# Kernel tuning notes

Hardware: AMD Instinct MI355X
Metric: run time of the kernel (lower is better)

## Reference

```python
import jax, jax.numpy as jnp
from jax import lax

D_MODEL = 1024
BATCH = 4
SEQ = 8192
DEPTH = 1
DEC_BATCH = 128
DEC_SEQ = 8
PAST_LEN = 16384

HEAD_DIM = 64
D_ATTN = D_MODEL // 2
D_RWKV = D_MODEL - D_ATTN
N_HEADS = D_ATTN // HEAD_DIM
N_KV_HEADS = 2
GQA_GROUP = N_HEADS // N_KV_HEADS
D_KV = N_KV_HEADS * HEAD_DIM
WINDOW = 128
BLOCK = 128
ROPE_THETA = 10000.0
RWKV_HEADS = D_RWKV // HEAD_DIM
D_DECAY_LORA = 32
D_A_LORA = 32
D_GATE_LORA = 96
D_SHIFT = 3 * D_RWKV + D_DECAY_LORA + D_A_LORA + D_GATE_LORA
D_IN = D_ATTN + 2 * D_KV + D_SHIFT
D_FF = 2816
CONV_W = 3
RMS_EPS = 1e-6
GN_EPS = 64e-5
NEG_INF = -1e30


def _rms_norm(x, g):
    xf = x.astype(jnp.float32)
    y = xf * lax.rsqrt(jnp.mean(xf * xf, axis=-1, keepdims=True) + RMS_EPS)
    return (y * g.astype(jnp.float32)).astype(x.dtype)


def _rope(x, pos):
    half = HEAD_DIM // 2
    inv = ROPE_THETA ** (-jnp.arange(half, dtype=jnp.float32) / half)
    ang = pos.astype(jnp.float32)[:, None] * inv[None, :]
    cos = jnp.cos(ang)[None, :, None, :]
    sin = jnp.sin(ang)[None, :, None, :]
    xf = x.astype(jnp.float32)
    x1, x2 = xf[..., :half], xf[..., half:]
    return jnp.concatenate([x1 * cos - x2 * sin, x2 * cos + x1 * sin], axis=-1).astype(x.dtype)


def _attend_with_sinks(q, k, v, mask, sinks):
    s = jnp.einsum('...qkgd,...skd->...kgqs', q, k,
                   preferred_element_type=jnp.float32) * (HEAD_DIM ** -0.5)
    s = jnp.where(mask[..., None, None, :, :], s, NEG_INF)
    sink = sinks.astype(jnp.float32)[:, :, None, None]
    m = jnp.maximum(jnp.max(s, axis=-1, keepdims=True), sink)
    p = jnp.exp(s - m)
    p = (p / (jnp.sum(p, axis=-1, keepdims=True) + jnp.exp(sink - m))).astype(v.dtype)
    return jnp.einsum('...kgqs,...skd->...qkgd', p, v)


def _attn_prompt(q, k, v, sinks):
    B, T = q.shape[:2]
    nb = T // BLOCK
    qb = q.reshape(B, nb, BLOCK, N_KV_HEADS, GQA_GROUP, HEAD_DIM)
    kb = k.reshape(B, nb, BLOCK, N_KV_HEADS, HEAD_DIM)
    vb = v.reshape(B, nb, BLOCK, N_KV_HEADS, HEAD_DIM)
    pad = ((0, 0), (1, 0), (0, 0), (0, 0), (0, 0))
    kcat = jnp.concatenate([jnp.pad(kb, pad)[:, :-1], kb], axis=2)
    vcat = jnp.concatenate([jnp.pad(vb, pad)[:, :-1], vb], axis=2)
    qi = jnp.arange(BLOCK)[:, None]
    sj = jnp.arange(2 * BLOCK)[None, :]
    dist = qi + BLOCK - sj
    band = (dist >= 0) & (dist <= WINDOW)
    valid = (jnp.arange(nb)[:, None, None] > 0) | (sj >= BLOCK)[None]
    mask = band[None] & valid
    sk = sinks.reshape(N_KV_HEADS, GQA_GROUP)
    o = _attend_with_sinks(qb, kcat, vcat, mask, sk)
    return o.reshape(B, T, D_ATTN)


def _attn_sample(q, k, v, ck, cv, sinks):
    Bd, L = q.shape[:2]
    kcat = jnp.concatenate([ck, k], axis=1)
    vcat = jnp.concatenate([cv, v], axis=1)
    qi = jnp.arange(L)[:, None]
    sj = jnp.arange(WINDOW + L)[None, :]
    dist = qi + WINDOW - sj
    mask = (dist >= 0) & (dist <= WINDOW)
    sk = sinks.reshape(N_KV_HEADS, GQA_GROUP)
    o = _attend_with_sinks(q.reshape(Bd, L, N_KV_HEADS, GQA_GROUP, HEAD_DIM), kcat, vcat, mask, sk)
    return o.reshape(Bd, L, D_ATTN), kcat[:, -WINDOW:], vcat[:, -WINDOW:]


def _rwkv7(h, shift_prev, s0, mu, w0, w_decay_up, a0, w_a_up, w_g_up, k_k, k_a, r_k, gn_w, gn_b):
    B, T, _ = h.shape
    f32 = jnp.float32
    hprev = jnp.concatenate([shift_prev[:, None, :], h[:, :-1]], axis=1)
    hs = h + (hprev - h) * mu
    cuts = [D_RWKV, 2 * D_RWKV, 3 * D_RWKV, 3 * D_RWKV + D_DECAY_LORA,
            3 * D_RWKV + D_DECAY_LORA + D_A_LORA]
    r, k, v, wd, ad, gd = jnp.split(hs, cuts, axis=-1)
    w = -jax.nn.softplus(-(w0 + jnp.tanh(wd) @ w_decay_up)) - 0.5
    decay = jnp.exp(-jnp.exp(w.astype(f32)))
    a = jax.nn.sigmoid(a0 + ad @ w_a_up)
    g = jax.nn.sigmoid(gd) @ w_g_up
    heads = lambda t: t.astype(f32).reshape(B, T, RWKV_HEADS, HEAD_DIM)
    kk = heads(k * k_k)
    kk = kk * lax.rsqrt(jnp.maximum(jnp.sum(kk * kk, axis=-1, keepdims=True), 1e-24))
    k = k * (1.0 + (a - 1.0) * k_a)
    r_h, k_h, v_h, a_h, w_h = heads(r), heads(k), heads(v), heads(a), heads(decay)
    xs = tuple(jnp.moveaxis(t, 1, 0) for t in (r_h, w_h, k_h, v_h, kk, a_h))

    def step(S, inp):
        r_t, w_t, k_t, v_t, kk_t, a_t = inp
        sa = jnp.einsum('bhij,bhj->bhi', S, kk_t)
        S = (S * w_t[:, :, None, :] - sa[..., None] * (kk_t * a_t)[:, :, None, :]
             + v_t[..., None] * k_t[:, :, None, :])
        return S, jnp.einsum('bhij,bhj->bhi', S, r_t)

    S_T, ys = lax.scan(step, s0.astype(f32), xs)
    y = jnp.moveaxis(ys, 0, 1)
    mean = jnp.mean(y, axis=-1, keepdims=True)
    var = jnp.mean(jnp.square(y - mean), axis=-1, keepdims=True)
    y = ((y - mean) * lax.rsqrt(var + GN_EPS)).reshape(B, T, D_RWKV) * gn_w + gn_b
    bonus = jnp.sum(r_h * k_h * r_k.astype(f32), axis=-1, keepdims=True) * v_h
    y = (y + bonus.reshape(B, T, D_RWKV)) * g
    return y.astype(h.dtype), h[:, -1], S_T.astype(s0.dtype)


def _conv_ffn(x, conv_prev, w_ffn_in, conv_w, conv_b, w_ffn_out):
    T = x.shape[1]
    gu = x @ w_ffn_in
    z, u = gu[..., :D_FF], gu[..., D_FF:]
    zp = jnp.concatenate([conv_prev, z], axis=1)
    zc = conv_b + conv_w[0] * zp[:, 0:T]
    for j in range(1, CONV_W):
        zc = zc + conv_w[j] * zp[:, j:j + T]
    hid = jax.nn.silu(zc) * u
    return hid @ w_ffn_out, zp[:, -(CONV_W - 1):]


def _layer(x, pos, ck, cv, shift_prev, s0, conv_prev,
           g_pre_mix, w_in, attn_sinks, mu_shift, w0, w_decay_up, a0, w_a_up, w_g_up,
           k_k, k_a, r_k, gn_w, gn_b, w_out, g_post_mix, g_pre_ffn, w_ffn_in, conv_w,
           conv_b, w_ffn_out, g_post_ffn):
    B, T, _ = x.shape
    hn = _rms_norm(x, g_pre_mix)
    proj = hn @ w_in
    q = proj[..., :D_ATTN].reshape(B, T, N_HEADS, HEAD_DIM)
    k = proj[..., D_ATTN:D_ATTN + D_KV].reshape(B, T, N_KV_HEADS, HEAD_DIM)
    v = proj[..., D_ATTN + D_KV:D_ATTN + 2 * D_KV].reshape(B, T, N_KV_HEADS, HEAD_DIM)
    h_rw = proj[..., D_ATTN + 2 * D_KV:]
    q = _rope(q, pos)
    k = _rope(k, pos)
    if ck is None:
        o_attn = _attn_prompt(q, k, v, attn_sinks)
        new_k, new_v = k[:, -WINDOW:], v[:, -WINDOW:]
    else:
        o_attn, new_k, new_v = _attn_sample(q, k, v, ck, cv, attn_sinks)
    o_rw, new_shift, new_S = _rwkv7(h_rw, shift_prev, s0, mu_shift, w0, w_decay_up, a0,
                                    w_a_up, w_g_up, k_k, k_a, r_k, gn_w, gn_b)
    mix = jnp.concatenate([o_attn, o_rw], axis=-1) @ w_out
    x = x + _rms_norm(mix, g_post_mix)
    f, new_conv = _conv_ffn(_rms_norm(x, g_pre_ffn), conv_prev, w_ffn_in, conv_w, conv_b, w_ffn_out)
    x = x + _rms_norm(f, g_post_ffn)
    return x, (new_k, new_v, new_shift, new_S, new_conv)


def setup_inputs(seed: int = 0) -> dict:
    key = jax.random.key(seed)
    ks = jax.random.split(key, 32)
    nrm = lambda i, shape, s: jax.random.normal(ks[i], shape, jnp.float32) * s
    unif = lambda i, shape, lo, hi: jax.random.uniform(ks[i], shape, jnp.float32, lo, hi)
    L = DEPTH
    return {
        "x_prompt": nrm(0, (BATCH, SEQ, D_MODEL), 1.0),
        "x_sample": nrm(1, (DEC_BATCH, DEC_SEQ, D_MODEL), 1.0),
        "cache_k_win": nrm(2, (L, DEC_BATCH, WINDOW, N_KV_HEADS, HEAD_DIM), 1.0),
        "cache_v_win": nrm(3, (L, DEC_BATCH, WINDOW, N_KV_HEADS, HEAD_DIM), 1.0),
        "state_shift": nrm(4, (L, DEC_BATCH, D_SHIFT), 1.0),
        "state_wkv": nrm(5, (L, DEC_BATCH, RWKV_HEADS, HEAD_DIM, HEAD_DIM), 0.3),
        "state_conv": nrm(6, (L, DEC_BATCH, CONV_W - 1, D_FF), 1.0),
        "g_pre_mix": 1.0 + nrm(7, (L, D_MODEL), 0.05),
        "w_in": nrm(8, (L, D_MODEL, D_IN), D_MODEL ** -0.5),
        "attn_sinks": nrm(9, (L, N_HEADS), 0.5),
        "mu_shift": unif(10, (L, D_SHIFT), 0.0, 1.0),
        "w0": unif(11, (L, D_RWKV), -1.5, 1.5),
        "w_decay_up": nrm(12, (L, D_DECAY_LORA, D_RWKV), 0.1),
        "a0": nrm(13, (L, D_RWKV), 0.1),
        "w_a_up": nrm(14, (L, D_A_LORA, D_RWKV), 0.1),
        "w_g_up": nrm(15, (L, D_GATE_LORA, D_RWKV), D_GATE_LORA ** -0.5),
        "k_k": 0.85 + nrm(16, (L, D_RWKV), 0.05),
        "k_a": 1.0 + nrm(17, (L, D_RWKV), 0.05),
        "r_k": nrm(18, (L, RWKV_HEADS, HEAD_DIM), 0.1),
        "gn_w": 1.0 + nrm(19, (L, D_RWKV), 0.05),
        "gn_b": nrm(20, (L, D_RWKV), 0.01),
        "w_out": nrm(21, (L, D_MODEL, D_MODEL), D_MODEL ** -0.5),
        "g_post_mix": 1.0 + nrm(22, (L, D_MODEL), 0.05),
        "g_pre_ffn": 1.0 + nrm(23, (L, D_MODEL), 0.05),
        "w_ffn_in": nrm(24, (L, D_MODEL, 2 * D_FF), D_MODEL ** -0.5),
        "conv_w": nrm(25, (L, CONV_W, D_FF), CONV_W ** -0.5),
        "conv_b": nrm(26, (L, D_FF), 0.01),
        "w_ffn_out": nrm(27, (L, D_FF, D_MODEL), D_FF ** -0.5),
        "g_post_ffn": 1.0 + nrm(28, (L, D_MODEL), 0.05),
    }


def reference(x_prompt, x_sample, cache_k_win, cache_v_win, state_shift, state_wkv, state_conv,
              g_pre_mix, w_in, attn_sinks, mu_shift, w0, w_decay_up, a0, w_a_up, w_g_up,
              k_k, k_a, r_k, gn_w, gn_b, w_out, g_post_mix, g_pre_ffn, w_ffn_in, conv_w,
              conv_b, w_ffn_out, g_post_ffn):
    B, T = x_prompt.shape[:2]
    pos_p = jnp.arange(T, dtype=jnp.int32)
    pos_s = PAST_LEN + jnp.arange(x_sample.shape[1], dtype=jnp.int32)
    xp, xs = x_prompt, x_sample
    st_p, st_s = [], []
    for l in range(DEPTH):
        lw = (g_pre_mix[l], w_in[l], attn_sinks[l], mu_shift[l], w0[l], w_decay_up[l], a0[l],
              w_a_up[l], w_g_up[l], k_k[l], k_a[l], r_k[l], gn_w[l], gn_b[l], w_out[l],
              g_post_mix[l], g_pre_ffn[l], w_ffn_in[l], conv_w[l], conv_b[l], w_ffn_out[l],
              g_post_ffn[l])
        zero_shift = jnp.zeros((B, D_SHIFT), xp.dtype)
        zero_wkv = jnp.zeros((B, RWKV_HEADS, HEAD_DIM, HEAD_DIM), xp.dtype)
        zero_conv = jnp.zeros((B, CONV_W - 1, D_FF), xp.dtype)
        xp, sp = _layer(xp, pos_p, None, None, zero_shift, zero_wkv, zero_conv, *lw)
        xs, ss = _layer(xs, pos_s, cache_k_win[l], cache_v_win[l], state_shift[l],
                        state_wkv[l], state_conv[l], *lw)
        st_p.append(sp)
        st_s.append(ss)
    stk = lambda outs, i: jnp.stack([o[i] for o in outs], axis=0)
    return (xp, xs,
            stk(st_p, 0), stk(st_p, 1), stk(st_p, 2), stk(st_p, 3), stk(st_p, 4),
            stk(st_s, 0), stk(st_s, 1), stk(st_s, 2), stk(st_s, 3), stk(st_s, 4))
```

## Files before the change

### kernel.hip

```cpp
#include <hip/hip_runtime.h>
#include <hip/hip_cooperative_groups.h>
#include <cstdio>
#include <cstdint>
#include <utility>
namespace cg = cooperative_groups;

#ifndef MK_PER_PHASE
#define MK_PER_PHASE 0
#endif

#define LAS __attribute__((address_space(3)))
typedef unsigned short bf16_t;
typedef short bf16x8 __attribute__((ext_vector_type(8)));
typedef float f32x4 __attribute__((ext_vector_type(4)));
typedef float f32x2 __attribute__((ext_vector_type(2)));
typedef unsigned u32x4 __attribute__((ext_vector_type(4)));
typedef unsigned u32x2 __attribute__((ext_vector_type(2)));

constexpr int DM = 1024, NB = 4, T = 8192, MP = NB * T, DB = 128, DT = 8, MS = DB * DT, M = MP + MS;
constexpr int WIN = 128, DSH = 1696, DINP = 2560, DFF = 2816, DFFH = 1408;
constexpr float RMS_EPS = 1e-6f, GN_EPS = 64e-5f;
constexpr float QSCALE = 0.125f * 1.4426950408889634f;
constexpr size_t O_Y = 0, O_KWP = 34603008, O_VWP = 34668544, O_SHP = 34734080, O_WKVP = 34740864, O_CVP = 34871936,
                 O_KWS = 34894464, O_VWS = 36991616, O_SHS = 39088768, O_WKVS = 39305856, O_CVS = 43500160;
// ... 366 lines not shown
struct Args { const float* in[29]; float* out; unsigned char* ws; int ph_lo, ph_hi; };
struct Frame {
    LAS unsigned char* lds; unsigned char* ws; float* out; const float* const* in;
    int tid, lane, wave, G, bid;
};
__device__ __forceinline__ const float* xrow_ptr(const Frame& F, int m) { return m < MP ? F.in[0] + (size_t)m * DM : F.in[1] + (size_t)(m - MP) * DM; }

template <class MAP>
__device__ __forceinline__ void p0_transpose_item(const float* W, int K, int N, int Nout, bf16_t* WT, LAS float* scr, int item, int lane, MAP map) {
    const int nblk = Nout / 32, kb = item / nblk, nb = item % nblk, k0 = 64 * kb, n0 = 32 * nb;
    const int src = map(n0 + (lane & 31));
    float tv[32];
#pragma unroll
    for (int i = 0; i < 32; ++i) { const int kk = 2 * i + (lane >> 5); tv[i] = src >= 0 ? W[(size_t)(k0 + kk) * N + src] : 0.f; }
#pragma unroll
    for (int i = 0; i < 32; ++i) { const int kk = 2 * i + (lane >> 5); scr[kk * 33 + (lane & 31)] = tv[i]; }
    asm volatile("s_waitcnt lgkmcnt(0)" ::: "memory");
    const int c = lane & 7;
#pragma unroll
    for (int j = 0; j < 4; ++j) { const int n = (lane >> 3) + 8 * j; const LAS float* s = scr + (8 * c) * 33 + n;
        u32x4 o; o.x = pk2(s[0 * 33], s[1 * 33]); o.y = pk2(s[2 * 33], s[3 * 33]); o.z = pk2(s[4 * 33], s[5 * 33]); o.w = pk2(s[6 * 33], s[7 * 33]);
        *(u32x4*)(WT + (size_t)(n0 + n) * K + k0 + 8 * c) = o; }
    asm volatile("s_waitcnt lgkmcnt(0)" ::: "memory");
}
struct MapIn { __device__ int operator()(int n) const { if (n < 640) { const int w = n & 63; return (n & ~63) + (w >> 3) * 4 + (w & 3) + 32 * ((w >> 2) & 1); } return n < 2464 ? n : -1; } };
struct MapId { __device__ int operator()(int n) const { return n; } };
struct MapFfn { __device__ int operator()(int n) const { const int tile = n >> 8, sub = n & 255, ch = tile * 128 + (sub & 127); return sub < 128 ? ch : DFF + ch; } };

__device__ __forceinline__ void p0_prologue(Frame& F) {
    LAS float* scr = (LAS float*)(F.lds + F.wave * 16384);
    const int gw = F.bid * NWAVES + F.wave, NGW = F.G * NWAVES;
    constexpr int I_IN = 16 * (DINP / 32), I_OUT = 16 * 32, I_FI = 16 * (2 * DFF / 32), I_FO = (DFF / 64) * 32;
    constexpr int NITEMS = I_IN + I_OUT + I_FI + I_FO;
#pragma unroll 1
    for (int pass = 0; pass < 2; ++pass) {
    const bool rows_now = (pass == 0) == ((F.wave & 1) != 0);
    if (!rows_now)
    for (int it = gw; it < NITEMS; it += NGW) {
        int r = it;
        if (r < I_IN) { p0_transpose_item(F.in[8], DM, 2464, DINP, (bf16_t*)(F.ws + WS_WIN), scr, r, F.lane, MapIn()); continue; } r -= I_IN;
        if (r < I_OUT) { p0_transpose_item(F.in[21], DM, DM, DM, (bf16_t*)(F.ws + WS_WOUT), scr, r, F.lane, MapId()); continue; } r -= I_OUT;
        if (r < I_FI) { p0_transpose_item(F.in[24], DM, 2 * DFF, 2 * DFF, (bf16_t*)(F.ws + WS_WFI), scr, r, F.lane, MapFfn()); continue; } r -= I_FI;
        p0_transpose_item(F.in[27], DFF, DM, DM, (bf16_t*)(F.ws + WS_WFO), scr, r, F.lane, MapId());
    }
    float* rope = (float*)(F.ws + WS_ROPE);
    if (pass == 0)
    for (int e = F.bid * NT + F.tid; e < (T + DT) * 32; e += F.G * NT) {
        const int pidx = e >> 5, i = e & 31; const int pos = pidx < T ? pidx : 16384 + (pidx - T);
        const float inv = (float)exp2(-(double)i * (13.287712379549449 / 32.0));
        const float angf = (float)pos * inv;
        const double a = (double)angf;
        const double TWO_PI = 6.283185307179586476925286766559;
        const double n = rint(a / TWO_PI);
        const double r = a - n * TWO_PI;
        const double r2 = r * r;
        double c = 1.0, s = 1.0, tc = 1.0, ts = 1.0;
#pragma unroll
        for (int k = 1; k <= 14; ++k) { tc = -tc * r2 * (1.0 / (double)((2 * k - 1) * (2 * k))); ts = -ts * r2 * (1.0 / (double)((2 * k) * (2 * k + 1))); c += tc; s += ts; }
        s *= r;
        rope[(size_t)e * 2] = (float)c; rope[(size_t)e * 2 + 1] = (float)s;
    }
    const float* g = F.in[7];
    bf16_t* XN = (bf16_t*)(F.ws + WS_XN);
    if (rows_now)
    for (int m = gw; m < M; m += NGW) {
        const f32x4* xr = (const f32x4*)xrow_ptr(F, m) + F.lane;
        f32x4 v[4]; float s = 0.f;
#pragma unroll
        for (int j = 0; j < 4; ++j) { v[j] = __builtin_nontemporal_load(xr + 64 * j); s += (v[j].x * v[j].x + v[j].y * v[j].y) + (v[j].z * v[j].z + v[j].w * v[j].w); }
        const float rstd = 1.0f / sqrtf(wave_sum(s) * (1.f / DM) + RMS_EPS);
        u32x2* o8 = (u32x2*)(XN + (size_t)m * DM) + F.lane;
#pragma unroll
        for (int j = 0; j < 4; ++j) { const f32x4 gg = ((const f32x4*)g)[64 * j + F.lane]; u32x2 w; w.x = pk2(v[j].x * rstd * gg.x, v[j].y * rstd * gg.y); w.y = pk2(v[j].z * rstd * gg.z, v[j].w * rstd * gg.w); o8[64 * j] = w; }
    }
    }
}

__device__ __forceinline__ float hprev_val(const Frame& F, const bf16_t* HRW, int m, int col) {
    const RowInfo ri = row_info(m);
    if (ri.t == 0) return ri.samp ? F.in[4][(size_t)ri.b * DSH + col] : 0.f;
    return bf2f(HRW[(size_t)(m - 1) * DSH + col]);
}
__device__ __forceinline__ f32x4 ld_bf4(const bf16_t* p) { const u32x2 w = *(const u32x2*)p; return (f32x4){bflo(w.x), bfhi(w.x), bflo(w.y), bfhi(w.y)}; }
__device__ __forceinline__ f32x4 hs4(const Frame& F, const bf16_t* HRW, int m, const RowInfo& ri, int col) {
    const f32x4 h = ld_bf4(HRW + (size_t)m * DSH + col);
    f32x4 hp;
    if (ri.t == 0) hp = ri.samp ? *(const f32x4*)(F.in[4] + (size_t)ri.b * DSH + col) : (f32x4){0.f, 0.f, 0.f, 0.f};
    else hp = ld_bf4(HRW + (size_t)(m - 1) * DSH + col);
    const f32x4 mu = *(const f32x4*)(F.in[10] + col);
    return h + (hp - h) * mu;
}
__device__ __forceinline__ float xsum_fq(float v) {
    { auto r = __builtin_amdgcn_permlane16_swap(__float_as_uint(v), __float_as_uint(v), false, false); v = __uint_as_float(r[0]) + __uint_as_float(r[1]); }
    { auto r = __builtin_amdgcn_permlane32_swap(__float_as_uint(v), __float_as_uint(v), false, false); v = __uint_as_float(r[0]) + __uint_as_float(r[1]); }
    return v;
}
__device__ __forceinline__ u32x2 pk4(const f32x4 v) { u32x2 w; w.x = cvt_pk_bf16(v[0], v[1]); w.y = cvt_pk_bf16(v[2], v[3]); return w; }
__device__ __forceinline__ bf16x8 wfrag(const float* W, int k0, int fq, int ch) {
    u32x4 w; const float* p = W + (size_t)(k0 + 8 * fq) * 512 + ch;
    w.x = cvt_pk_bf16(p[0], p[512]); w.y = cvt_pk_bf16(p[1024], p[1536]); w.z = cvt_pk_bf16(p[2048], p[2560]); w.w = cvt_pk_bf16(p[3072], p[3584]);
    return __builtin_bit_cast(bf16x8, w);
}
#ifndef PREP_DUP
#define PREP_DUP 1
#endif
#ifndef POST_DUP
#define POST_DUP 1
#endif
__device__ __forceinline__ void prep_phase(Frame& F) {
    const bf16_t* HRW = (const bf16_t*)(F.ws + WS_HRW);
    bf16_t* SR = (bf16_t*)(F.ws + WS_SR); bf16_t* SK = (bf16_t*)(F.ws + WS_SK); bf16_t* SV = (bf16_t*)(F.ws + WS_SV);
    bf16_t* SKK = (bf16_t*)(F.ws + WS_SKK); bf16_t* SB = (bf16_t*)(F.ws + WS_SB); float* SW = (float*)(F.ws + WS_SW);
    const int fr = F.lane & 15, fq = F.lane >> 4, h = F.wave;
    bf16x8 Aw[4], Aa[4];
#pragma unroll
    for (int nt = 0; nt < 4; ++nt) { Aw[nt] = wfrag(F.in[12], 0, fq, h * 64 + nt * 16 + fr); Aa[nt] = wfrag(F.in[14], 0, fq, h * 64 + nt * 16 + fr); }
    constexpr int NTILE = M / 16;
    for (int tile_ = F.bid; tile_ < NTILE * PREP_DUP; tile_ += F.G) {
        const int m = (tile_ % NTILE) * 16 + fr;
        const RowInfo ri = row_info(m);
        bf16x8 xw, xa;
        { const f32x4 a0 = hs4(F, HRW, m, ri, 1536 + 8 * fq), a1 = hs4(F, HRW, m, ri, 1540 + 8 * fq);
          f32x4 t0, t1;
#pragma unroll
          for (int i = 0; i < 4; ++i) { t0[i] = 1.f - 2.f * __builtin_amdgcn_rcpf(__expf(2.f * a0[i]) + 1.f); t1[i] = 1.f - 2.f * __builtin_amdgcn_rcpf(__expf(2.f * a1[i]) + 1.f); }
          const u32x2 p0 = pk4(t0), p1 = pk4(t1); u32x4 w; w.x = p0.x; w.y = p0.y; w.z = p1.x; w.w = p1.y; xw = __builtin_bit_cast(bf16x8, w); }
        { const f32x4 a0 = hs4(F, HRW, m, ri, 1568 + 8 * fq), a1 = hs4(F, HRW, m, ri, 1572 + 8 * fq);
          const u32x2 p0 = pk4(a0), p1 = pk4(a1); u32x4 w; w.x = p0.x; w.y = p0.y; w.z = p1.x; w.w = p1.y; xa = __builtin_bit_cast(bf16x8, w); }
        f32x4 kkr[4], av[4]; float ss = 0.f;
#pragma unroll
        for (int nt = 0; nt < 4; ++nt) {
            const int c4 = h * 64 + nt * 16 + 4 * fq;
            const f32x4 z = {0.f, 0.f, 0.f, 0.f};
            const f32x4 accw = __builtin_amdgcn_mfma_f32_16x16x32_bf16(Aw[nt], xw, z, 0, 0, 0);
            const f32x4 acca = __builtin_amdgcn_mfma_f32_16x16x32_bf16(Aa[nt], xa, z, 0, 0, 0);
            const f32x4 r = hs4(F, HRW, m, ri, c4), k = hs4(F, HRW, m, ri, 512 + c4), v = hs4(F, HRW, m, ri, 1024 + c4);
            const f32x4 w0 = *(const f32x4*)(F.in[11] + c4), a0 = *(const f32x4*)(F.in[13] + c4), kkc = *(const f32x4*)(F.in[16] + c4), kac = *(const f32x4*)(F.in[17] + c4);
            f32x4 decay, a, k2;
#pragma unroll
            for (int j = 0; j < 4; ++j) {
                const float x = -(w0[j] + accw[j]);
                const float sp = fmaxf(x, 0.f) + __logf(1.f + __expf(-fabsf(x)));
                decay[j] = __expf(-__expf(-sp - 0.5f));
                a[j] = sigmoidf_(a0[j] + acca[j]);
                k2[j] = k[j] * (1.f + (a[j] - 1.f) * kac[j]);
            }
            const f32x4 kk = k * kkc;
            ss += (kk[0] * kk[0] + kk[1] * kk[1]) + (kk[2] * kk[2] + kk[3] * kk[3]);
            kkr[nt] = kk; av[nt] = a;
            const size_t o = (size_t)m * 512 + c4;
            *(f32x4*)(SW + o) = decay; *(u32x2*)(SR + o) = pk4(r); *(u32x2*)(SK + o) = pk4(k2); *(u32x2*)(SV + o) = pk4(v);
        }
        ss = xsum_fq(ss);
        const float rs = rsqrtf(fmaxf(ss, 1e-24f));
#pragma unroll
        for (int nt = 0; nt < 4; ++nt) {
            const size_t o = (size_t)m * 512 + h * 64 + nt * 16 + 4 * fq;
            const f32x4 kk = kkr[nt] * rs;
            *(u32x2*)(SKK + o) = pk4(kk); *(u32x2*)(SB + o) = pk4(kk * av[nt]);
        }
    }
}

__device__ __forceinline__ void sample_attn_phase(Frame& F) {
    constexpr int NK = WIN + DT, KS = 68;
    LAS float* Kl = (LAS float*)F.lds;
    LAS float* Vl = Kl + NK * KS;
    LAS float* Pl = Vl + NK * KS;
    const bf16_t* Q = (const bf16_t*)(F.ws + WS_Q);
    bf16_t* OC = (bf16_t*)(F.ws + WS_OCAT);
    for (int unit = F.bid; unit < DB * 2; unit += F.G) {
        const int b = unit >> 1, kvh = unit & 1;
        for (int e = F.tid; e < NK * 16; e += NT) {
            const int key = e >> 4, d4 = (e & 15) * 4;
            f32x4 kv, vv;
            if (key < WIN) { kv = *(const f32x4*)(F.in[2] + ((size_t)(b * WIN + key) * 2 + kvh) * 64 + d4); vv = *(const f32x4*)(F.in[3] + ((size_t)(b * WIN + key) * 2 + kvh) * 64 + d4); }
            else { kv = *(const f32x4*)(F.out + O_KWS + ((size_t)(b * WIN + key - DT) * 2 + kvh) * 64 + d4); vv = *(const f32x4*)(F.out + O_VWS + ((size_t)(b * WIN + key - DT) * 2 + kvh) * 64 + d4); }
            *(LAS f32x4*)(Kl + key * KS + d4) = kv; *(LAS f32x4*)(Vl + key * KS + d4) = vv;
            if (key >= DT && key < WIN) { *(f32x4*)(F.out + O_KWS + ((size_t)(b * WIN + key - DT) * 2 + kvh) * 64 + d4) = kv; *(f32x4*)(F.out + O_VWS + ((size_t)(b * WIN + key - DT) * 2 + kvh) * 64 + d4) = vv; }
        }
        __syncthreads();
        const int qi = F.tid >> 4, sub = F.tid & 15;
        const int t = qi >> 2, g = qi & 3, head = kvh * 4 + g;
        const int m = MP + b * DT + t;
        float mx = F.in[9][head] * 1.4426950408889634f;
        {
            const bf16_t* qp = Q + (size_t)m * 512 + head * 64;
            float q[64];
#pragma unroll
            for (int i = 0; i < 8; ++i) { const u32x4 w = *(const u32x4*)(qp + 8 * i); q[8 * i] = bflo(w.x); q[8 * i + 1] = bfhi(w.x); q[8 * i + 2] = bflo(w.y); q[8 * i + 3] = bfhi(w.y); q[8 * i + 4] = bflo(w.z); q[8 * i + 5] = bfhi(w.z); q[8 * i + 6] = bflo(w.w); q[8 * i + 7] = bfhi(w.w); }
#pragma unroll 1
            for (int key = sub; key < NK; key += 16) {
// ... 300 lines not shown
    for (int chain = sblk; chain < DB * 8; chain += nsblk) {
        const int b = chain >> 3, h = chain & 7; const int m0 = MP + b * DT;
        for (int e = F.tid; e < 6 * DT * 64; e += NT) {
            const int st = e >> 9, row = (e >> 6) & 7, ch = e & 63; const size_t o = (size_t)(m0 + row) * 512 + h * 64 + ch;
            float val;
            if (st == 0) val = ((const float*)(F.ws + WS_SW))[o];
            else { const size_t base = st == 1 ? WS_SB : st == 2 ? WS_SKK : st == 3 ? WS_SK : st == 4 ? WS_SR : WS_SV; val = bf2f(((const bf16_t*)(F.ws + base))[o]); if (st == 1) val = -val; }
            img[row * SSTR + st * 64 + ch] = val;
        }
        __syncthreads();
#pragma unroll 1
        for (int rnd = 0; rnd < 2; ++rnd) {
            const int vrow = (rnd * 8 + F.wave) * 4 + rl;
            const float* s0 = F.in[5] + ((size_t)chain * 64 + vrow) * 64 + cgi * 4;
            const f32x4 S = *(const f32x4*)s0;
            ScanState Z; Z.s01 = (f32x2){S[0], S[1]}; Z.s23 = (f32x2){S[2], S[3]}; Z.ykeep = 0.f; Z.ypart = 0.f;
            Z.c0 = load_ops<SSTR>(img, 0, cgi, vrow); Z.c1 = load_ops<SSTR>(img, 1, cgi, vrow);
            scan_group<SSTR, DT>(img, 0, vrow, cgi, Z, Y + (size_t)m0 * 512 + h * 64 + vrow);
            *(f32x4*)(F.out + O_WKVS + ((size_t)chain * 64 + vrow) * 64 + cgi * 4) = (f32x4){Z.s01.x, Z.s01.y, Z.s23.x, Z.s23.y};
        }
        __syncthreads();
    }
}

__device__ __forceinline__ void post_phase(Frame& F) {
    const bf16_t* HRW = (const bf16_t*)(F.ws + WS_HRW);
    const bf16_t* SR = (const bf16_t*)(F.ws + WS_SR); const bf16_t* SK = (const bf16_t*)(F.ws + WS_SK); const bf16_t* SV = (const bf16_t*)(F.ws + WS_SV);
    const float* Y = F.out; bf16_t* OC = (bf16_t*)(F.ws + WS_OCAT);
    const int fr = F.lane & 15, fq = F.lane >> 4, h = F.wave;
    bf16x8 Ag[4][3];
#pragma unroll
    for (int nt = 0; nt < 4; ++nt)
#pragma unroll
        for (int s3 = 0; s3 < 3; ++s3) Ag[nt][s3] = wfrag(F.in[15], 32 * s3, fq, h * 64 + nt * 16 + fr);
    constexpr int NTILE = M / 16;
    for (int tile_ = F.bid; tile_ < NTILE * POST_DUP; tile_ += F.G) {
        const int m = (tile_ % NTILE) * 16 + fr;
        const RowInfo ri = row_info(m);
        bf16x8 xg[3];
#pragma unroll
        for (int s3 = 0; s3 < 3; ++s3) {
            const f32x4 a0 = hs4(F, HRW, m, ri, 1600 + 32 * s3 + 8 * fq), a1 = hs4(F, HRW, m, ri, 1604 + 32 * s3 + 8 * fq);
            f32x4 t0, t1;
#pragma unroll
            for (int i = 0; i < 4; ++i) { t0[i] = sigmoidf_(a0[i]); t1[i] = sigmoidf_(a1[i]); }
            const u32x2 p0 = pk4(t0), p1 = pk4(t1); u32x4 w; w.x = p0.x; w.y = p0.y; w.z = p1.x; w.w = p1.y; xg[s3] = __builtin_bit_cast(bf16x8, w);
        }
        f32x4 y4[4], v4[4], g4[4]; float sy = 0.f, dot = 0.f;
#pragma unroll
        for (int nt = 0; nt < 4; ++nt) {
            const int c4 = h * 64 + nt * 16 + 4 * fq; const size_t o = (size_t)m * 512 + c4;
            f32x4 g = {0.f, 0.f, 0.f, 0.f};
#pragma unroll
            for (int s3 = 0; s3 < 3; ++s3) g = __builtin_amdgcn_mfma_f32_16x16x32_bf16(Ag[nt][s3], xg[s3], g, 0, 0, 0);
            g4[nt] = g;
            const f32x4 y = *(const f32x4*)(Y + o); const f32x4 r = ld_bf4(SR + o), k = ld_bf4(SK + o); v4[nt] = ld_bf4(SV + o);
            const f32x4 rk = *(const f32x4*)(F.in[18] + c4);
            y4[nt] = y; sy += (y[0] + y[1]) + (y[2] + y[3]);
            const f32x4 p = r * k * rk; dot += (p[0] + p[1]) + (p[2] + p[3]);
        }
        const float mean = xsum_fq(sy) * (1.f / 64.f); dot = xsum_fq(dot);
        float sq = 0.f;
#pragma unroll
        for (int nt = 0; nt < 4; ++nt) { y4[nt] = y4[nt] - mean; const f32x4 d = y4[nt]; sq += (d[0] * d[0] + d[1] * d[1]) + (d[2] * d[2] + d[3] * d[3]); }
        const float rstd = rsqrtf(xsum_fq(sq) * (1.f / 64.f) + GN_EPS);
#pragma unroll
        for (int nt = 0; nt < 4; ++nt) {
            const int c4 = h * 64 + nt * 16 + 4 * fq;
            const f32x4 gw = *(const f32x4*)(F.in[19] + c4), gb = *(const f32x4*)(F.in[20] + c4);
            const f32x4 o = (y4[nt] * rstd * gw + gb + v4[nt] * dot) * g4[nt];
            *(u32x2*)(OC + (size_t)m * DM + 512 + c4) = pk4(o);
        }
    }
}

__device__ __forceinline__ void rows_mid(Frame& F) {
    const int gw = F.bid * NWAVES + F.wave, NGW = F.G * NWAVES;
    const f32x4* g1 = (const f32x4*)F.in[22]; const f32x4* g2 = (const f32x4*)F.in[23];
    bf16_t* XN = (bf16_t*)(F.ws + WS_XN);
    for (int m = gw; m < M; m += NGW) {
        const f32x4* xr = (const f32x4*)xrow_ptr(F, m) + F.lane;
        const u32x2* mb = (const u32x2*)((const bf16_t*)(F.ws + WS_MIX) + (size_t)m * DM) + F.lane;
        f32x4 v[4]; float s = 0.f;
#pragma unroll
        for (int j = 0; j < 4; ++j) { const u32x2 w = mb[64 * j]; v[j] = (f32x4){bflo(w.x), bfhi(w.x), bflo(w.y), bfhi(w.y)}; s += (v[j].x * v[j].x + v[j].y * v[j].y) + (v[j].z * v[j].z + v[j].w * v[j].w); }
        const float rstd = 1.0f / sqrtf(wave_sum(s) * (1.f / DM) + RMS_EPS);
        float s2 = 0.f;
#pragma unroll
        for (int j = 0; j < 4; ++j) { v[j] = __builtin_nontemporal_load(xr + 64 * j) + v[j] * rstd * g1[64 * j + F.lane]; s2 += (v[j].x * v[j].x + v[j].y * v[j].y) + (v[j].z * v[j].z + v[j].w * v[j].w); }
        const float rstd2 = 1.0f / sqrtf(wave_sum(s2) * (1.f / DM) + RMS_EPS);
        u32x2* o8 = (u32x2*)(XN + (size_t)m * DM) + F.lane;
#pragma unroll
        for (int j = 0; j < 4; ++j) { const f32x4 gg = g2[64 * j + F.lane]; u32x2 w; w.x = pk2(v[j].x * rstd2 * gg.x, v[j].y * rstd2 * gg.y); w.y = pk2(v[j].z * rstd2 * gg.z, v[j].w * rstd2 * gg.w); o8[64 * j] = w; }
    }
}
__device__ __forceinline__ void rows_final(Frame& F) {
    const int gw = F.bid * NWAVES + F.wave, NGW = F.G * NWAVES;
    const f32x4* g0 = (const f32x4*)F.in[22]; const f32x4* g1 = (const f32x4*)F.in[28];
    const bf16_t* Fb = (const bf16_t*)(F.ws + WS_F);
    for (int m = gw; m < M; m += NGW) {
        f32x4* yr = (f32x4*)(F.out + (size_t)m * DM) + F.lane; const u32x2* fr = (const u32x2*)(Fb + (size_t)m * DM) + F.lane;
        const f32x4* xr = (const f32x4*)xrow_ptr(F, m) + F.lane; const u32x2* mb = (const u32x2*)((const bf16_t*)(F.ws + WS_MIX) + (size_t)m * DM) + F.lane;
        f32x4 v[4], x1[4]; float s = 0.f, sm = 0.f;
#pragma unroll
// ... 32 lines not shown
        *(u32x4*)(HID + (size_t)m * DFF + ch) = w;
    }
}

constexpr int NPHASE = 10;
__global__ void __launch_bounds__(NT, 2) fwd_megakernel(Args args) {
    extern __shared__ __attribute__((aligned(16))) unsigned char lds_raw[];
    Frame F;
    F.lds = (LAS unsigned char*)lds_raw; F.ws = args.ws; F.out = args.out; F.in = args.in;
    F.tid = threadIdx.x; F.lane = F.tid & 63; F.wave = __builtin_amdgcn_readfirstlane(F.tid >> 6); F.G = gridDim.x; F.bid = blockIdx.x;
    const int lo = args.ph_lo, hi = args.ph_hi;
#ifndef PH_MASK
#define PH_MASK 0x3ff
#endif
#ifndef DUP_MASK
#define DUP_MASK 0
#endif
#define IN(k) (((PH_MASK >> (k)) & 1) && lo <= (k) && (k) < hi)
#define REP(k) for (int rep_ = 0; rep_ < 1 + ((DUP_MASK >> (k)) & 1); ++rep_)
    unsigned* barw = (unsigned*)F.ws;
    volatile LAS unsigned* bst = (volatile LAS unsigned*)(F.lds + LDS_BYTES - 64);
    if (F.tid < 2) bst[F.tid] = 0u;
    XcdBarrier xbar; xbar.bar = barw; xbar.x = 0; xbar.st = bst;
    bool posted = false;
    if (lo + 1 < hi && F.bid == 0) { for (int i = F.tid; i < XCD_BAR_WORDS; i += NT) barw[i] = 0u; }
#define SEAM(k) do { if (IN(k) && IN((k) + 1)) { if (!posted) { cg::this_grid().sync(); xbar = xcd_barrier_post(barw, bst); posted = true; } else xcd_barrier(xbar); } } while (0)
    bf16_t* XN = (bf16_t*)(F.ws + WS_XN);
    if (IN(0)) REP(0) { p0_prologue(F); } SEAM(0);
    if (IN(1)) REP(1) {
        pg8::Gemm g{XN, (const bf16_t*)(F.ws + WS_WIN), M, DINP, DM, DM, DM, 0}; pg8::StaticOrder S; S.init(M, DINP, F.G, F.bid);
        Epi1 E{(const float*)(F.ws + WS_ROPE), (bf16_t*)(F.ws + WS_Q), (bf16_t*)(F.ws + WS_K), (bf16_t*)(F.ws + WS_VT), (bf16_t*)(F.ws + WS_HRW), F.out};
        pg8::gemm_phase<Epi1, true>(F.lds, g, S, E);
    } SEAM(1);
    if (IN(2)) { if (F.bid & 1) sample_attn_phase(F); prep_phase(F); if (!(F.bid & 1)) sample_attn_phase(F); } SEAM(2);
    if (IN(3)) {
        for (int u = F.bid; u < NB * 64 * 2; u += F.G) prompt_attn_unit(F, u);
        sample_scan(F, F.bid, F.G);
        for (int sb = F.bid; sb < 256; sb += F.G) prompt_scan(F, sb);
    } SEAM(3);
    if (IN(4)) REP(4) { post_phase(F); } SEAM(4);
    if (IN(5)) REP(5) {
        pg8::Gemm g{(const bf16_t*)(F.ws + WS_OCAT), (const bf16_t*)(F.ws + WS_WOUT), M, DM, DM, DM, DM, 0}; pg8::StaticOrder S; S.init(M, DM, F.G, F.bid);
        EpiBf16 E{(bf16_t*)(F.ws + WS_MIX), DM};
        pg8::gemm_phase<EpiBf16, true>(F.lds, g, S, E);
    } SEAM(5);
    if (IN(6)) { rows_mid(F); } SEAM(6);
    if (IN(7)) REP(7) {
        pg8::Gemm g{XN, (const bf16_t*)(F.ws + WS_WFI), 136 * 256, 2 * DFF, DM, DM, DM, 1}; pg8::StaticOrder S; S.init(136 * 256, 2 * DFF, F.G, F.bid);
        EpiConv E{(bf16_t*)(F.ws + WS_HID), F.out, F.in[25], F.in[26], F.in[6], (LAS float*)(F.lds + 131072)};
        pg8::gemm_phase<EpiConv, true>(F.lds, g, S, E);
    } SEAM(7);
    if (IN(8)) REP(11) {
        pg8::Gemm g{(const bf16_t*)(F.ws + WS_HID), (const bf16_t*)(F.ws + WS_WFO), M, DM, DFF, DFF, DFF, 0}; pg8::StaticOrder S; S.init(M, DM, F.G, F.bid);
        EpiBf16 E{(bf16_t*)(F.ws + WS_F), DM};
        pg8::gemm_phase<EpiBf16, true>(F.lds, g, S, E);
    } SEAM(8);
    if (IN(9)) { rows_final(F); }
#undef IN
#undef SEAM
}

extern "C" void kernel_launch(void* const* d_in, const int* in_sizes, int n_in, void* d_out, int out_size, void* d_ws, size_t ws_size, hipStream_t stream) {
    static int grid = 0;
    if (grid == 0) {
        if (n_in != 29 || ws_size < WS_END) { fprintf(stderr, "kernel_launch: unexpected n_in %d / ws_size %zu\n", n_in, ws_size); grid = -1; return; }
        int dev = 0, cus = 0, per_cu = 0;
        hipGetDevice(&dev); hipDeviceGetAttribute(&cus, hipDeviceAttributeMultiprocessorCount, dev);
// ... 19 lines not shown
```

Measured before the change: 2.018 ms.

## Permute MFMA weight columns for 8-wide vector accesses in prep/post; simplify phase ordering

The A-fragment channel mapping in the prep and post phases is permuted so each lane owns 8 contiguous channels, not two groups of 4. Loads and stores of the shift features, SR/SK/SV/SKK/SB/OC and Y can then be 16-byte instead of 8-byte, halving the number of memory instructions. The prologue drops its two-pass interleave of transposes and row normalisation across alternating waves. Phase 2 drops its odd/even block ordering of sample attention and prep, so every block runs prep then attention. Those last two reorderings may lose the overlap they were meant to give.

New measurement: 1.932 ms. 4.2% less time.

```diff
diff --git a/kernel.hip b/kernel.hip
--- a/kernel.hip
+++ b/kernel.hip
@@ -422,10 +422,6 @@
     const int gw = F.bid * NWAVES + F.wave, NGW = F.G * NWAVES;
     constexpr int I_IN = 16 * (DINP / 32), I_OUT = 16 * 32, I_FI = 16 * (2 * DFF / 32), I_FO = (DFF / 64) * 32;
     constexpr int NITEMS = I_IN + I_OUT + I_FI + I_FO;
-#pragma unroll 1
-    for (int pass = 0; pass < 2; ++pass) {
-    const bool rows_now = (pass == 0) == ((F.wave & 1) != 0);
-    if (!rows_now)
     for (int it = gw; it < NITEMS; it += NGW) {
         int r = it;
         if (r < I_IN) { p0_transpose_item(F.in[8], DM, 2464, DINP, (bf16_t*)(F.ws + WS_WIN), scr, r, F.lane, MapIn()); continue; } r -= I_IN;
@@ -434,7 +430,6 @@
         p0_transpose_item(F.in[27], DFF, DM, DM, (bf16_t*)(F.ws + WS_WFO), scr, r, F.lane, MapId());
     }
     float* rope = (float*)(F.ws + WS_ROPE);
-    if (pass == 0)
     for (int e = F.bid * NT + F.tid; e < (T + DT) * 32; e += F.G * NT) {
         const int pidx = e >> 5, i = e & 31; const int pos = pidx < T ? pidx : 16384 + (pidx - T);
         const float inv = (float)exp2(-(double)i * (13.287712379549449 / 32.0));
@@ -452,7 +447,6 @@
     }
     const float* g = F.in[7];
     bf16_t* XN = (bf16_t*)(F.ws + WS_XN);
-    if (rows_now)
     for (int m = gw; m < M; m += NGW) {
         const f32x4* xr = (const f32x4*)xrow_ptr(F, m) + F.lane;
         f32x4 v[4]; float s = 0.f;
@@ -462,7 +456,6 @@
         u32x2* o8 = (u32x2*)(XN + (size_t)m * DM) + F.lane;
 #pragma unroll
         for (int j = 0; j < 4; ++j) { const f32x4 gg = ((const f32x4*)g)[64 * j + F.lane]; u32x2 w; w.x = pk2(v[j].x * rstd * gg.x, v[j].y * rstd * gg.y); w.y = pk2(v[j].z * rstd * gg.z, v[j].w * rstd * gg.w); o8[64 * j] = w; }
-    }
     }
 }
 
@@ -479,6 +472,19 @@
     else hp = ld_bf4(HRW + (size_t)(m - 1) * DSH + col);
     const f32x4 mu = *(const f32x4*)(F.in[10] + col);
     return h + (hp - h) * mu;
+}
+struct F8 { f32x4 a, b; };
+__device__ __forceinline__ F8 ld_bf8(const bf16_t* p) { const u32x4 w = *(const u32x4*)p; F8 r; r.a = (f32x4){bflo(w.x), bfhi(w.x), bflo(w.y), bfhi(w.y)}; r.b = (f32x4){bflo(w.z), bfhi(w.z), bflo(w.w), bfhi(w.w)}; return r; }
+__device__ __forceinline__ u32x4 pk8(const f32x4 a, const f32x4 b) { u32x4 w; w.x = cvt_pk_bf16(a[0], a[1]); w.y = cvt_pk_bf16(a[2], a[3]); w.z = cvt_pk_bf16(b[0], b[1]); w.w = cvt_pk_bf16(b[2], b[3]); return w; }
+__device__ __forceinline__ F8 hs8(const Frame& F, const bf16_t* HRW, int m, const RowInfo& ri, int col) {
+    const F8 h = ld_bf8(HRW + (size_t)m * DSH + col);
+    F8 hp;
+    if (ri.t == 0) {
+        if (ri.samp) { hp.a = *(const f32x4*)(F.in[4] + (size_t)ri.b * DSH + col); hp.b = *(const f32x4*)(F.in[4] + (size_t)ri.b * DSH + col + 4); }
+        else { hp.a = (f32x4){0.f, 0.f, 0.f, 0.f}; hp.b = (f32x4){0.f, 0.f, 0.f, 0.f}; }
+    } else hp = ld_bf8(HRW + (size_t)(m - 1) * DSH + col);
+    const f32x4 mua = *(const f32x4*)(F.in[10] + col), mub = *(const f32x4*)(F.in[10] + col + 4);
+    F8 r; r.a = h.a + (hp.a - h.a) * mua; r.b = h.b + (hp.b - h.b) * mub; return r;
 }
 __device__ __forceinline__ float xsum_fq(float v) {
     { auto r = __builtin_amdgcn_permlane16_swap(__float_as_uint(v), __float_as_uint(v), false, false); v = __uint_as_float(r[0]) + __uint_as_float(r[1]); }
@@ -504,50 +510,57 @@
     const int fr = F.lane & 15, fq = F.lane >> 4, h = F.wave;
     bf16x8 Aw[4], Aa[4];
 #pragma unroll
-    for (int nt = 0; nt < 4; ++nt) { Aw[nt] = wfrag(F.in[12], 0, fq, h * 64 + nt * 16 + fr); Aa[nt] = wfrag(F.in[14], 0, fq, h * 64 + nt * 16 + fr); }
+    for (int nt = 0; nt < 4; ++nt) { const int ch = h * 64 + 16 * (fr >> 2) + 4 * nt + (fr & 3); Aw[nt] = wfrag(F.in[12], 0, fq, ch); Aa[nt] = wfrag(F.in[14], 0, fq, ch); }
     constexpr int NTILE = M / 16;
     for (int tile_ = F.bid; tile_ < NTILE * PREP_DUP; tile_ += F.G) {
         const int m = (tile_ % NTILE) * 16 + fr;
         const RowInfo ri = row_info(m);
         bf16x8 xw, xa;
-        { const f32x4 a0 = hs4(F, HRW, m, ri, 1536 + 8 * fq), a1 = hs4(F, HRW, m, ri, 1540 + 8 * fq);
+        { const F8 a = hs8(F, HRW, m, ri, 1536 + 8 * fq);
           f32x4 t0, t1;
 #pragma unroll
-          for (int i = 0; i < 4; ++i) { t0[i] = 1.f - 2.f * __builtin_amdgcn_rcpf(__expf(2.f * a0[i]) + 1.f); t1[i] = 1.f - 2.f * __builtin_amdgcn_rcpf(__expf(2.f * a1[i]) + 1.f); }
-          const u32x2 p0 = pk4(t0), p1 = pk4(t1); u32x4 w; w.x = p0.x; w.y = p0.y; w.z = p1.x; w.w = p1.y; xw = __builtin_bit_cast(bf16x8, w); }
-        { const f32x4 a0 = hs4(F, HRW, m, ri, 1568 + 8 * fq), a1 = hs4(F, HRW, m, ri, 1572 + 8 * fq);
-          const u32x2 p0 = pk4(a0), p1 = pk4(a1); u32x4 w; w.x = p0.x; w.y = p0.y; w.z = p1.x; w.w = p1.y; xa = __builtin_bit_cast(bf16x8, w); }
+          for (int i = 0; i < 4; ++i) { t0[i] = 1.f - 2.f * __builtin_amdgcn_rcpf(__expf(2.f * a.a[i]) + 1.f); t1[i] = 1.f - 2.f * __builtin_amdgcn_rcpf(__expf(2.f * a.b[i]) + 1.f); }
+          xw = __builtin_bit_cast(bf16x8, pk8(t0, t1)); }
+        { const F8 a = hs8(F, HRW, m, ri, 1568 + 8 * fq); xa = __builtin_bit_cast(bf16x8, pk8(a.a, a.b)); }
         f32x4 kkr[4], av[4]; float ss = 0.f;
 #pragma unroll
-        for (int nt = 0; nt < 4; ++nt) {
-            const int c4 = h * 64 + nt * 16 + 4 * fq;
+        for (int np = 0; np < 2; ++np) {
+            const int c8 = h * 64 + 16 * fq + 8 * np;
             const f32x4 z = {0.f, 0.f, 0.f, 0.f};
-            const f32x4 accw = __builtin_amdgcn_mfma_f32_16x16x32_bf16(Aw[nt], xw, z, 0, 0, 0);
-            const f32x4 acca = __builtin_amdgcn_mfma_f32_16x16x32_bf16(Aa[nt], xa, z, 0, 0, 0);
-            const f32x4 r = hs4(F, HRW, m, ri, c4), k = hs4(F, HRW, m, ri, 512 + c4), v = hs4(F, HRW, m, ri, 1024 + c4);
-            const f32x4 w0 = *(const f32x4*)(F.in[11] + c4), a0 = *(const f32x4*)(F.in[13] + c4), kkc = *(const f32x4*)(F.in[16] + c4), kac = *(const f32x4*)(F.in[17] + c4);
-            f32x4 decay, a, k2;
-#pragma unroll
-            for (int j = 0; j < 4; ++j) {
-                const float x = -(w0[j] + accw[j]);
-                const float sp = fmaxf(x, 0.f) + __logf(1.f + __expf(-fabsf(x)));
-                decay[j] = __expf(-__expf(-sp - 0.5f));
-                a[j] = sigmoidf_(a0[j] + acca[j]);
-                k2[j] = k[j] * (1.f + (a[j] - 1.f) * kac[j]);
+            f32x4 accw[2], acca[2];
+#pragma unroll
+            for (int q = 0; q < 2; ++q) { accw[q] = __builtin_amdgcn_mfma_f32_16x16x32_bf16(Aw[2 * np + q], xw, z, 0, 0, 0); acca[q] = __builtin_amdgcn_mfma_f32_16x16x32_bf16(Aa[2 * np + q], xa, z, 0, 0, 0); }
+            const F8 r8 = hs8(F, HRW, m, ri, c8), k8 = hs8(F, HRW, m, ri, 512 + c8), v8 = hs8(F, HRW, m, ri, 1024 + c8);
+            f32x4 dec[2], k2[2];
+#pragma unroll
+            for (int q = 0; q < 2; ++q) {
+                const int c4 = c8 + 4 * q;
+                const f32x4 k = q ? k8.b : k8.a;
+                const f32x4 w0 = *(const f32x4*)(F.in[11] + c4), a0 = *(const f32x4*)(F.in[13] + c4), kkc = *(const f32x4*)(F.in[16] + c4), kac = *(const f32x4*)(F.in[17] + c4);
+                f32x4 a;
+#pragma unroll
+                for (int j = 0; j < 4; ++j) {
+                    const float x = -(w0[j] + accw[q][j]);
+                    const float sp = fmaxf(x, 0.f) + __logf(1.f + __expf(-fabsf(x)));
+                    dec[q][j] = __expf(-__expf(-sp - 0.5f));
+                    a[j] = sigmoidf_(a0[j] + acca[q][j]);
+                    k2[q][j] = k[j] * (1.f + (a[j] - 1.f) * kac[j]);
+                }
+                const f32x4 kk = k * kkc;
+                ss += (kk[0] * kk[0] + kk[1] * kk[1]) + (kk[2] * kk[2] + kk[3] * kk[3]);
+                kkr[2 * np + q] = kk; av[2 * np + q] = a;
             }
-            const f32x4 kk = k * kkc;
-            ss += (kk[0] * kk[0] + kk[1] * kk[1]) + (kk[2] * kk[2] + kk[3] * kk[3]);
-            kkr[nt] = kk; av[nt] = a;
-            const size_t o = (size_t)m * 512 + c4;
-            *(f32x4*)(SW + o) = decay; *(u32x2*)(SR + o) = pk4(r); *(u32x2*)(SK + o) = pk4(k2); *(u32x2*)(SV + o) = pk4(v);
+            const size_t o = (size_t)m * 512 + c8;
+            *(f32x4*)(SW + o) = dec[0]; *(f32x4*)(SW + o + 4) = dec[1];
+            *(u32x4*)(SR + o) = pk8(r8.a, r8.b); *(u32x4*)(SK + o) = pk8(k2[0], k2[1]); *(u32x4*)(SV + o) = pk8(v8.a, v8.b);
         }
         ss = xsum_fq(ss);
         const float rs = rsqrtf(fmaxf(ss, 1e-24f));
 #pragma unroll
-        for (int nt = 0; nt < 4; ++nt) {
-            const size_t o = (size_t)m * 512 + h * 64 + nt * 16 + 4 * fq;
-            const f32x4 kk = kkr[nt] * rs;
-            *(u32x2*)(SKK + o) = pk4(kk); *(u32x2*)(SB + o) = pk4(kk * av[nt]);
+        for (int np = 0; np < 2; ++np) {
+            const size_t o = (size_t)m * 512 + h * 64 + 16 * fq + 8 * np;
+            const f32x4 ka = kkr[2 * np] * rs, kb = kkr[2 * np + 1] * rs;
+            *(u32x4*)(SKK + o) = pk8(ka, kb); *(u32x4*)(SB + o) = pk8(ka * av[2 * np], kb * av[2 * np + 1]);
         }
     }
 }
@@ -914,7 +927,7 @@
 #pragma unroll
     for (int nt = 0; nt < 4; ++nt)
 #pragma unroll
-        for (int s3 = 0; s3 < 3; ++s3) Ag[nt][s3] = wfrag(F.in[15], 32 * s3, fq, h * 64 + nt * 16 + fr);
+        for (int s3 = 0; s3 < 3; ++s3) Ag[nt][s3] = wfrag(F.in[15], 32 * s3, fq, h * 64 + 16 * (fr >> 2) + 4 * nt + (fr & 3));
     constexpr int NTILE = M / 16;
     for (int tile_ = F.bid; tile_ < NTILE * POST_DUP; tile_ += F.G) {
         const int m = (tile_ % NTILE) * 16 + fr;
@@ -922,24 +935,27 @@
         bf16x8 xg[3];
 #pragma unroll
         for (int s3 = 0; s3 < 3; ++s3) {
-            const f32x4 a0 = hs4(F, HRW, m, ri, 1600 + 32 * s3 + 8 * fq), a1 = hs4(F, HRW, m, ri, 1604 + 32 * s3 + 8 * fq);
+            const F8 a = hs8(F, HRW, m, ri, 1600 + 32 * s3 + 8 * fq);
             f32x4 t0, t1;
 #pragma unroll
-            for (int i = 0; i < 4; ++i) { t0[i] = sigmoidf_(a0[i]); t1[i] = sigmoidf_(a1[i]); }
-            const u32x2 p0 = pk4(t0), p1 = pk4(t1); u32x4 w; w.x = p0.x; w.y = p0.y; w.z = p1.x; w.w = p1.y; xg[s3] = __builtin_bit_cast(bf16x8, w);
+            for (int i = 0; i < 4; ++i) { t0[i] = sigmoidf_(a.a[i]); t1[i] = sigmoidf_(a.b[i]); }
+            xg[s3] = __builtin_bit_cast(bf16x8, pk8(t0, t1));
         }
         f32x4 y4[4], v4[4], g4[4]; float sy = 0.f, dot = 0.f;
 #pragma unroll
-        for (int nt = 0; nt < 4; ++nt) {
-            const int c4 = h * 64 + nt * 16 + 4 * fq; const size_t o = (size_t)m * 512 + c4;
-            f32x4 g = {0.f, 0.f, 0.f, 0.f};
-#pragma unroll
-            for (int s3 = 0; s3 < 3; ++s3) g = __builtin_amdgcn_mfma_f32_16x16x32_bf16(Ag[nt][s3], xg[s3], g, 0, 0, 0);
-            g4[nt] = g;
-            const f32x4 y = *(const f32x4*)(Y + o); const f32x4 r = ld_bf4(SR + o), k = ld_bf4(SK + o); v4[nt] = ld_bf4(SV + o);
-            const f32x4 rk = *(const f32x4*)(F.in[18] + c4);
-            y4[nt] = y; sy += (y[0] + y[1]) + (y[2] + y[3]);
-            const f32x4 p = r * k * rk; dot += (p[0] + p[1]) + (p[2] + p[3]);
+        for (int np = 0; np < 2; ++np) {
+            const int c8 = h * 64 + 16 * fq + 8 * np; const size_t o = (size_t)m * 512 + c8;
+#pragma unroll
+            for (int q = 0; q < 2; ++q) { f32x4 g = {0.f, 0.f, 0.f, 0.f};
+#pragma unroll
+                for (int s3 = 0; s3 < 3; ++s3) g = __builtin_amdgcn_mfma_f32_16x16x32_bf16(Ag[2 * np + q][s3], xg[s3], g, 0, 0, 0);
+                g4[2 * np + q] = g; }
+            const f32x4 ya = *(const f32x4*)(Y + o), yb = *(const f32x4*)(Y + o + 4);
+            const F8 r8 = ld_bf8(SR + o), k8 = ld_bf8(SK + o), v8 = ld_bf8(SV + o);
+            const f32x4 rka = *(const f32x4*)(F.in[18] + c8), rkb = *(const f32x4*)(F.in[18] + c8 + 4);
+            y4[2 * np] = ya; y4[2 * np + 1] = yb; v4[2 * np] = v8.a; v4[2 * np + 1] = v8.b;
+            sy += ((ya[0] + ya[1]) + (ya[2] + ya[3])) + ((yb[0] + yb[1]) + (yb[2] + yb[3]));
+            const f32x4 pa = r8.a * k8.a * rka, pb = r8.b * k8.b * rkb; dot += ((pa[0] + pa[1]) + (pa[2] + pa[3])) + ((pb[0] + pb[1]) + (pb[2] + pb[3]));
         }
         const float mean = xsum_fq(sy) * (1.f / 64.f); dot = xsum_fq(dot);
         float sq = 0.f;
@@ -947,11 +963,13 @@
         for (int nt = 0; nt < 4; ++nt) { y4[nt] = y4[nt] - mean; const f32x4 d = y4[nt]; sq += (d[0] * d[0] + d[1] * d[1]) + (d[2] * d[2] + d[3] * d[3]); }
         const float rstd = rsqrtf(xsum_fq(sq) * (1.f / 64.f) + GN_EPS);
 #pragma unroll
-        for (int nt = 0; nt < 4; ++nt) {
-            const int c4 = h * 64 + nt * 16 + 4 * fq;
-            const f32x4 gw = *(const f32x4*)(F.in[19] + c4), gb = *(const f32x4*)(F.in[20] + c4);
-            const f32x4 o = (y4[nt] * rstd * gw + gb + v4[nt] * dot) * g4[nt];
-            *(u32x2*)(OC + (size_t)m * DM + 512 + c4) = pk4(o);
+        for (int np = 0; np < 2; ++np) {
+            const int c8 = h * 64 + 16 * fq + 8 * np;
+            f32x4 oo[2];
+#pragma unroll
+            for (int q = 0; q < 2; ++q) { const int c4 = c8 + 4 * q; const f32x4 gw = *(const f32x4*)(F.in[19] + c4), gb = *(const f32x4*)(F.in[20] + c4);
+                oo[q] = (y4[2 * np + q] * rstd * gw + gb + v4[2 * np + q] * dot) * g4[2 * np + q]; }
+            *(u32x4*)(OC + (size_t)m * DM + 512 + c8) = pk8(oo[0], oo[1]);
         }
     }
 }
@@ -1050,7 +1068,7 @@
         Epi1 E{(const float*)(F.ws + WS_ROPE), (bf16_t*)(F.ws + WS_Q), (bf16_t*)(F.ws + WS_K), (bf16_t*)(F.ws + WS_VT), (bf16_t*)(F.ws + WS_HRW), F.out};
         pg8::gemm_phase<Epi1, true>(F.lds, g, S, E);
     } SEAM(1);
-    if (IN(2)) { if (F.bid & 1) sample_attn_phase(F); prep_phase(F); if (!(F.bid & 1)) sample_attn_phase(F); } SEAM(2);
+    if (IN(2)) REP(2) { prep_phase(F); sample_attn_phase(F); } SEAM(2);
     if (IN(3)) {
         for (int u = F.bid; u < NB * 64 * 2; u += F.G) prompt_attn_unit(F, u);
         sample_scan(F, F.bid, F.G);
```
